# Performance work log

Hardware: AMD Instinct MI355X
Metric: run time of the kernel (lower is better)

## Reference

```python
import math
import jax, jax.numpy as jnp
from jax import lax
import numpy as np

D_MODEL = 1024
BATCH = 2
SEQ = 8192
DEPTH = 4

N_HEADS_A = 4
HD_A = 64
WIDTH_A = N_HEADS_A * 2 * HD_A
DIL_PAIRS = ((128, 1), (512, 4), (2048, 16))
N_DIL = len(DIL_PAIRS)
N_HEADS_B = 4
HD_B = 128
WIDTH_B = N_HEADS_B * HD_B
SSM_GROUP = 16
SSM_STATE = 64
WIDTH_C = 512
N_GROUPS_C = WIDTH_C // SSM_GROUP
N_BRANCHES = 3
A_QK_COLS = 2 * N_HEADS_A * HD_A
B_QKV_COLS = N_DIL * N_HEADS_B * HD_B
IN_SIZES = (A_QK_COLS, A_QK_COLS, WIDTH_A, B_QKV_COLS, B_QKV_COLS, B_QKV_COLS, WIDTH_C, N_BRANCHES * D_MODEL)
IN_COLS = sum(IN_SIZES)
D_FF = 2816
CONV_WIDTH = 3
ROPE_THETA = 500000.0
ROPE_FRACTION = 4
Q_BLOCK = 128
EPS = 1e-6


def rms_norm(x, g):
    xf = x.astype(jnp.float32)
    y = xf * lax.rsqrt(jnp.mean(xf * xf, axis=-1, keepdims=True) + EPS)
    return (y * g.astype(jnp.float32)).astype(x.dtype)


def rope_tables(positions, head_dim):
    rot = head_dim // ROPE_FRACTION
    inv = ROPE_THETA ** (-jnp.arange(0, rot, 2, dtype=jnp.float32) / rot)
    ang = positions.astype(jnp.float32)[..., None] * inv
    return jnp.cos(ang)[:, :, None, :], jnp.sin(ang)[:, :, None, :]


def apply_rope(x, cos, sin):
    half = cos.shape[-1]
    x1 = x[..., :half].astype(jnp.float32)
    x2 = x[..., half:2 * half].astype(jnp.float32)
    rot = jnp.concatenate([x1 * cos - x2 * sin, x2 * cos + x1 * sin], axis=-1).astype(x.dtype)
    return jnp.concatenate([rot, x[..., 2 * half:]], axis=-1)


def diff_attention(q, k, v, lam):
    bsz, s_len, h2, d = q.shape
    n_h = h2 // 2
    nb = s_len // Q_BLOCK
    scale = 1.0 / math.sqrt(d)
    qb = q.reshape(bsz, nb, Q_BLOCK, h2, d).transpose(1, 0, 2, 3, 4)
    starts = jnp.arange(nb) * Q_BLOCK
    kpos = jnp.arange(s_len)

    def one_block(args):
        qblk, st = args
        s = jnp.einsum('bqhd,bkhd->bhqk', qblk, k, preferred_element_type=jnp.float32) * scale
        mask = kpos[None, :] <= (st + jnp.arange(Q_BLOCK))[:, None]
        p = jax.nn.softmax(jnp.where(mask, s, -jnp.inf), axis=-1)
        p = p.reshape(bsz, n_h, 2, Q_BLOCK, s_len)
        a = p[:, :, 0] - lam * p[:, :, 1]
        return jnp.einsum('bhqk,bkhe->bqhe', a.astype(v.dtype), v)

    out = lax.map(one_block, (qb, starts))
    return out.transpose(1, 0, 2, 3, 4).reshape(bsz, s_len, n_h, 2 * d)


def dilated_window_attention(q, k, v, window, dilation):
    bsz, s_len, n_h, hd = q.shape
    blk = window // dilation
    unit = blk * dilation
    s_pad = -(-s_len // unit) * unit
    nb = s_pad // unit
    scale = 1.0 / math.sqrt(hd)

    def to_blocks(t):
        t = jnp.pad(t, ((0, 0), (0, s_pad - s_len), (0, 0), (0, 0)))
        return t.reshape(bsz, nb, blk, dilation, n_h, hd)

    qb, kb, vb = to_blocks(q), to_blocks(k), to_blocks(v)
    prev = lambda t: jnp.concatenate([jnp.zeros_like(t[:, :1]), t[:, :-1]], axis=1)
    kk = jnp.concatenate([prev(kb), kb], axis=2)
    vv = jnp.concatenate([prev(vb), vb], axis=2)
    s = jnp.einsum('bnqrhd,bnkrhd->bnrhqk', qb, kk, preferred_element_type=jnp.float32) * scale
    i = jnp.arange(blk)[:, None] + blk
    j = jnp.arange(2 * blk)[None, :]
    rel = i - j
    band = (rel >= 0) & (rel <= blk)
    has_prev = jnp.arange(nb)[:, None, None] > 0
    valid = band[None] & (has_prev | (j >= blk)[None])
    s = jnp.where(valid[None, :, None, None], s, -jnp.inf)
    m = jnp.max(s, axis=-1, keepdims=True)
    p = jnp.exp(s - m)
    den = jnp.sum(p, axis=-1, keepdims=True)
    o = jnp.einsum('bnrhqk,bnkrhd->bnqrhd', (p / den).astype(v.dtype), vv)
    lse = (m + jnp.log(den))[..., 0]
    o = o.reshape(bsz, s_pad, n_h, hd)[:, :s_len]
    lse = lse.transpose(0, 1, 4, 2, 3).reshape(bsz, s_pad, n_h)[:, :s_len]
    return o, lse


def _complex_scan_combine(e1, e2):
    a1r, a1i, b1r, b1i = e1
    a2r, a2i, b2r, b2i = e2
    return (a2r * a1r - a2i * a1i,
            a2r * a1i + a2i * a1r,
            a2r * b1r - a2i * b1i + b2r,
            a2r * b1i + a2i * b1r + b2i)


def s5_branch(u, a_re, a_im, log_dt, b_re, b_im, c_re, c_im, d_skip, w_glu, b_glu):
    bsz, s_len, _ = u.shape
    f32 = jnp.float32
    uf = u.astype(f32)
    ug = uf.reshape(bsz, s_len, N_GROUPS_C, SSM_GROUP)
    a_re, a_im = a_re.astype(f32), a_im.astype(f32)
    dt = jnp.exp(log_dt.astype(f32))[:, None]
    mag = jnp.exp(a_re * dt)
    lb_re, lb_im = mag * jnp.cos(a_im * dt), mag * jnp.sin(a_im * dt)
    n_re, n_im = lb_re - 1.0, lb_im
    den = a_re * a_re + a_im * a_im
    f_re = (n_re * a_re + n_im * a_im) / den
    f_im = (n_im * a_re - n_re * a_im) / den
    b_re, b_im = b_re.astype(f32), b_im.astype(f32)
    bb_re = f_re[..., None] * b_re - f_im[..., None] * b_im
    bb_im = f_re[..., None] * b_im + f_im[..., None] * b_re
    bu_re = jnp.einsum('gpc,bsgc->bsgp', bb_re, ug)
    bu_im = jnp.einsum('gpc,bsgc->bsgp', bb_im, ug)
    la_re = jnp.broadcast_to(lb_re, bu_re.shape)
    la_im = jnp.broadcast_to(lb_im, bu_re.shape)
    _, _, x_re, x_im = lax.associative_scan(_complex_scan_combine, (la_re, la_im, bu_re, bu_im), axis=1)
    y = (jnp.einsum('gcp,bsgp->bsgc', c_re.astype(f32), x_re)
         - jnp.einsum('gcp,bsgp->bsgc', c_im.astype(f32), x_im))
    y = y.reshape(bsz, s_len, WIDTH_C) + d_skip.astype(f32) * uf
    z = jax.nn.gelu(y).astype(u.dtype)
    return z * jax.nn.sigmoid(z @ w_glu + b_glu)


def conv_ffn(h, w_up, conv_w, conv_b, w_down):
    a, b = jnp.split(h @ w_up, 2, axis=-1)
    s_len = a.shape[1]
    ap = jnp.pad(a, ((0, 0), (CONV_WIDTH - 1, 0), (0, 0)))
    a = conv_b + sum(conv_w[j] * ap[:, j:j + s_len] for j in range(CONV_WIDTH))
    return (jax.nn.silu(a) * b) @ w_down


def setup_inputs(seed: int = 0) -> dict:
    key = jax.random.key(seed)
    ks = iter(jax.random.split(key, 40))
    f32 = jnp.float32
    L = DEPTH
    nrm = lambda shape, scale: scale * jax.random.normal(next(ks), shape, f32)
    gain = lambda shape: 1.0 + 0.02 * jax.random.normal(next(ks), shape, f32)
    state_idx = jnp.arange(SSM_STATE, dtype=f32)
    return {
        "x": jax.random.normal(next(ks), (BATCH, SEQ, D_MODEL), f32),
        "positions": jnp.broadcast_to(jnp.arange(SEQ, dtype=jnp.int32), (BATCH, SEQ)),
        "attn_norm_g": gain((L, D_MODEL)),
        "w_in": nrm((L, D_MODEL, IN_COLS), D_MODEL ** -0.5),
        "b_gate": nrm((L, N_BRANCHES * D_MODEL), 0.01),
        "qn_a": gain((L, HD_A)),
        "kn_a": gain((L, HD_A)),
        "lam_q1": nrm((L, HD_A), 0.1),
        "lam_k1": nrm((L, HD_A), 0.1),
        "lam_q2": nrm((L, HD_A), 0.1),
        "lam_k2": nrm((L, HD_A), 0.1),
        "subln_g": gain((L, 2 * HD_A)),
        "w_br_a": nrm((L, WIDTH_A, D_MODEL), WIDTH_A ** -0.5),
        "qn_b": gain((L, HD_B)),
        "kn_b": gain((L, HD_B)),
        "w_br_b": nrm((L, WIDTH_B, D_MODEL), WIDTH_B ** -0.5),
        "ssm_a_re": -0.5 + nrm((L, N_GROUPS_C, SSM_STATE), 0.01),
        "ssm_a_im": jnp.pi * state_idx + nrm((L, N_GROUPS_C, SSM_STATE), 0.01),
        "ssm_log_dt": jax.random.uniform(next(ks), (L, N_GROUPS_C), f32, math.log(1e-3), math.log(1e-1)),
        "ssm_b_re": nrm((L, N_GROUPS_C, SSM_STATE, SSM_GROUP), (2 * SSM_GROUP) ** -0.5),
        "ssm_b_im": nrm((L, N_GROUPS_C, SSM_STATE, SSM_GROUP), (2 * SSM_GROUP) ** -0.5),
        "ssm_c_re": nrm((L, N_GROUPS_C, SSM_GROUP, SSM_STATE), (2 * SSM_STATE) ** -0.5),
        "ssm_c_im": nrm((L, N_GROUPS_C, SSM_GROUP, SSM_STATE), (2 * SSM_STATE) ** -0.5),
        "ssm_d": nrm((L, WIDTH_C), 1.0),
        "w_glu": nrm((L, WIDTH_C, WIDTH_C), WIDTH_C ** -0.5),
        "b_glu": nrm((L, WIDTH_C), 0.01),
        "w_br_c": nrm((L, WIDTH_C, D_MODEL), WIDTH_C ** -0.5),
        "w_out": nrm((L, D_MODEL, D_MODEL), D_MODEL ** -0.5),
        "ffn_norm_g": gain((L, D_MODEL)),
        "w_up": nrm((L, D_MODEL, 2 * D_FF), D_MODEL ** -0.5),
        "conv_w": nrm((L, CONV_WIDTH, D_FF), CONV_WIDTH ** -0.5),
        "conv_b": nrm((L, D_FF), 0.01),
        "w_down": nrm((L, D_FF, D_MODEL), D_FF ** -0.5),
    }


def reference(x, positions, attn_norm_g, w_in, b_gate, qn_a, kn_a, lam_q1, lam_k1, lam_q2, lam_k2,
              subln_g, w_br_a, qn_b, kn_b, w_br_b, ssm_a_re, ssm_a_im, ssm_log_dt, ssm_b_re, ssm_b_im,
              ssm_c_re, ssm_c_im, ssm_d, w_glu, b_glu, w_br_c, w_out, ffn_norm_g, w_up, conv_w, conv_b,
              w_down):
    bsz, s_len, _ = x.shape
    split_idx = np.cumsum(IN_SIZES)[:-1].tolist()
    cos_a, sin_a = rope_tables(positions, HD_A)
    cos_b, sin_b = rope_tables(positions, HD_B)
    for l in range(DEPTH):
        h = rms_norm(x, attn_norm_g[l])
        proj = h @ w_in[l]
        a_q, a_k, a_v, b_q, b_k, b_v, c_u, gates = jnp.split(proj, split_idx, axis=-1)

        qa = apply_rope(rms_norm(a_q.reshape(bsz, s_len, 2 * N_HEADS_A, HD_A), qn_a[l]), cos_a, sin_a)
        ka = apply_rope(rms_norm(a_k.reshape(bsz, s_len, 2 * N_HEADS_A, HD_A), kn_a[l]), cos_a, sin_a)
        va = a_v.reshape(bsz, s_len, N_HEADS_A, 2 * HD_A)
        lam_init = 0.8 - 0.6 * math.exp(-0.3 * l)
        lam = (jnp.exp(jnp.sum(lam_q1[l].astype(jnp.float32) * lam_k1[l].astype(jnp.float32)))
               - jnp.exp(jnp.sum(lam_q2[l].astype(jnp.float32) * lam_k2[l].astype(jnp.float32)))
               + lam_init)
        oa = diff_attention(qa, ka, va, lam)
# ... rest of the reference not shown
```

## Files before the change

### kernel.hip

```cpp
#include <hip/hip_runtime.h>
#include <hip/hip_cooperative_groups.h>
#include <cstdio>
#include <cstdint>
namespace pg8 {
#define PG8_LAS __attribute__((address_space(3)))
typedef unsigned short bf16_t;
typedef short bf16x8 __attribute__((ext_vector_type(8)));
typedef float f32x4 __attribute__((ext_vector_type(4)));
typedef unsigned u32x4 __attribute__((ext_vector_type(4)));
constexpr int BM = 256, BK = 64, HALF = 128, HTB = HALF * BK * 2  , STAGE_BYTES = 8 * HTB, NXCD = 8, WGM = 8;

__host__ __device__ __forceinline__ int lds_byte(int r, int c) { const int st = (r >> 4) * 2 + (c >> 5), rr = r & 15, cc = c & 31, ob = rr * 64 + cc * 2; return st * 1024 + (ob ^ (((ob >> 9) & 1) << 5)); }
__host__ __device__ __forceinline__ void stage_rc(int b, int& R, int& C) { const int st = b / 1024, sb = b % 1024, swz = sb ^ (((sb >> 9) & 1) << 5); R = (st >> 1) * 16 + swz / 64; C = (st & 1) * 32 + (swz % 64) / 2; }
__host__ __device__ __forceinline__ int perm32(int rho) { const int n = rho >> 4, i = rho & 15; return 8 * (i >> 2) + 4 * n + (i & 3); }


typedef unsigned u32x2 __attribute__((ext_vector_type(2)));
struct Unit { int pm, pn, g; };
struct Gemm { const char* A; const char* Bt; int K; int a_row, a_c16, a_kt; };

struct StaticOrder {
    int nM, nN, nwg, G, c; size_t ta, tb;
    __device__ void init(int M, int N, int G_, int c_, size_t ta_, size_t tb_) { nM = M / BM; nN = N / BM; nwg = nM * nN; G = G_; c = c_; ta = ta_; tb = tb_; }
    __device__ void init_tiles(int nM_, int nN_, int G_, int c_, size_t ta_, size_t tb_) { nM = nM_; nN = nN_; nwg = nM * nN; G = G_; c = c_; ta = ta_; tb = tb_; }
// ... 757 lines not shown
}
__device__ __forceinline__ int inproj_col(int n) {
    const int pn = n >> 8, p = n & 255, bj = p >> 7, wc = (p >> 5) & 3, fq = (p >> 3) & 3, j = p & 7;
    if (pn < 4) { const int d = bj ? 32 + 8 * fq + j : (j < 2 ? 2 * fq + j : (j < 4 ? 8 + 2 * fq + (j - 2) : 16 + 4 * fq + (j - 4))); return pn * 256 + wc * 64 + d; }
    if (pn >= 6 && pn < 18) { const int head = wc >> 1, w = wc & 1; const int d = w ? 64 + 32 * bj + 8 * fq + j : (bj ? 32 + 8 * fq + j : (j < 4 ? 4 * fq + j : 16 + 4 * fq + (j - 4))); return pn * 256 + head * 128 + d; }
    return n;
}
__device__ __forceinline__ int srccol(int mapid, int n) {
    if (mapid == 1) return inproj_col(n);
    if (mapid == 2) { const int pn = n >> 8, p = n & 255; return (p >> 7) * DFF + pn * 128 + (p & 127); }
    return n;
}
__device__ __forceinline__ void transpose_item(const float* W, int K, int N, bf16* WT, int mapid, LAS float* scr, int item, int lane, int ldw = 0, int koff = 0) {
    if (ldw == 0) ldw = K;
    const int nblk = N / 32, kb = item / nblk, nb = item % nblk, k0 = 64 * kb, n0 = 32 * nb;
    const int sc = srccol(mapid, n0 + (lane & 31));
    float tv[32];
#pragma unroll
    for (int i = 0; i < 32; ++i) tv[i] = W[(size_t)(k0 + 2 * i + (lane >> 5)) * N + sc];
#pragma unroll
    for (int i = 0; i < 32; ++i) scr[(2 * i + (lane >> 5)) * 33 + (lane & 31)] = tv[i];
    asm volatile("s_waitcnt lgkmcnt(0)" ::: "memory");
    const int c = lane & 7;
#pragma unroll
    for (int j = 0; j < 4; ++j) { const int n = (lane >> 3) + 8 * j; const LAS float* s = scr + (8 * c) * 33 + n;
        u32x4 o; o.x = cvt_pk_bf16(s[0 * 33], s[1 * 33]); o.y = cvt_pk_bf16(s[2 * 33], s[3 * 33]); o.z = cvt_pk_bf16(s[4 * 33], s[5 * 33]); o.w = cvt_pk_bf16(s[6 * 33], s[7 * 33]);
        *(u32x4*)(WT + (size_t)(n0 + n) * ldw + koff + k0 + 8 * c) = o; }
    asm volatile("s_waitcnt lgkmcnt(0)" ::: "memory");
}
__device__ __forceinline__ void rms_row(const float* xrow, const float* g, bf16* orow, float* ssq4, int lane) {
    const f32x4* xr = (const f32x4*)xrow + lane; const f32x4* gr = (const f32x4*)g + lane;
    f32x4 v[4]; float s = 0.f;
#pragma unroll
    for (int j = 0; j < 4; ++j) { v[j] = xr[64 * j]; s += (v[j].x * v[j].x + v[j].y * v[j].y) + (v[j].z * v[j].z + v[j].w * v[j].w); }
    const float tot = wave_sum(s, lane);
    if (lane < 4) ssq4[lane] = (lane == 0) ? tot : 0.f;
    u32x2* o8 = (u32x2*)orow + lane;
#pragma unroll
    for (int j = 0; j < 4; ++j) { const f32x4 gg = gr[64 * j]; u32x2 w; w.x = cvt_pk_bf16(v[j].x * gg.x, v[j].y * gg.y); w.y = cvt_pk_bf16(v[j].z * gg.z, v[j].w * gg.w); o8[64 * j] = w; }
}

#define XB_TMO      128
#define XB_XCNT(j)  (256  + 64 * (j))
#define XB_XSUB(j)  (1280 + 64 * (j))
#define XB_XGEN(j)  (2304 + 64 * (j))
#define XB_TOP      3328
#define XB_TOPGEN   3392
#define XCD_BAR_WORDS 3456
#define XB_SPIN_CAP (1u << 18)

__device__ __forceinline__ unsigned xb_ld(unsigned* p)              { return __hip_atomic_load(p, __ATOMIC_RELAXED, __HIP_MEMORY_SCOPE_AGENT); }
__device__ __forceinline__ unsigned xb_add(unsigned* p, unsigned v) { return __hip_atomic_fetch_add(p, v, __ATOMIC_RELAXED, __HIP_MEMORY_SCOPE_AGENT); }
__device__ __forceinline__ unsigned xb_xcc_id() { return (unsigned)__builtin_amdgcn_s_getreg((3 << 11) | 20) & 0xFu; }
#define XB_SPIN(cond, bar) do { unsigned _sp = 0; while (cond) { __builtin_amdgcn_s_sleep(1); \
    if ((++_sp & 255u) == 0u) { if (xb_ld(&(bar)[XB_TMO])) break; if (_sp > XB_SPIN_CAP) { atomicAdd(&(bar)[XB_TMO], 1u); break; } } } } while (0)

struct XcdBarrier {
    unsigned* bar; unsigned x;
    volatile LAS unsigned* st;
};

__device__ __forceinline__ XcdBarrier xcd_barrier_post(unsigned* bar, volatile LAS unsigned* st) {
    XcdBarrier b; b.bar = bar; b.x = xb_xcc_id(); b.st = st;
    if (threadIdx.x == 0) (void)xb_add(&bar[XB_XCNT(b.x)], 1u);
    return b;
}
__device__ __forceinline__ void xcd_barrier_complete(unsigned* bar, unsigned x, unsigned& nloc, unsigned& nx) {
    const unsigned G = gridDim.x * gridDim.y * gridDim.z;
    unsigned sum, cnt, mine, sp = 0u;
    for (;;) {
        sum = 0u; cnt = 0u; mine = 0u;
#pragma unroll
        for (unsigned j = 0; j < 16; ++j) { const unsigned c = xb_ld(&bar[XB_XCNT(j)]); sum += c; cnt += (c > 0u) ? 1u : 0u; mine = (j == x) ? c : mine; }
        if (sum == G) break;
        __builtin_amdgcn_s_sleep(1);
        if ((++sp & 255u) == 0u) { if (xb_ld(&bar[XB_TMO])) break; if (sp > XB_SPIN_CAP) { atomicAdd(&bar[XB_TMO], 1u); break; } }
    }
    nloc = mine > 0u ? mine : 1u; nx = cnt > 0u ? cnt : 1u;
}

__device__ __forceinline__ void xcd_barrier(const XcdBarrier& b) {
    asm volatile("s_waitcnt vmcnt(0)" ::: "memory");
    __syncthreads();
    if (threadIdx.x == 0) {
        unsigned* bar = b.bar;
        __builtin_amdgcn_s_waitcnt(0);
        unsigned nloc = b.st[0], nx = b.st[1];
        if (nloc == 0u) { xcd_barrier_complete(bar, b.x, nloc, nx); b.st[0] = nloc; b.st[1] = nx; }
        const unsigned old = xb_add(&bar[XB_XSUB(b.x)], 1u);
        const unsigned gen = old / nloc;
        if (old + 1u == (gen + 1u) * nloc) {
            __builtin_amdgcn_fence(__ATOMIC_RELEASE, "agent");
            asm volatile("s_waitcnt vmcnt(0)" ::: "memory");
            const unsigned og = xb_add(&bar[XB_TOP], 1u);
            const unsigned tg = og / nx;
            if (og + 1u == (tg + 1u) * nx) xb_add(&bar[XB_TOPGEN], 1u);
            else XB_SPIN(xb_ld(&bar[XB_TOPGEN]) == tg, bar);
            __builtin_amdgcn_fence(__ATOMIC_ACQUIRE, "agent");
            xb_add(&bar[XB_XGEN(b.x)], 1u);
            asm volatile("s_waitcnt vmcnt(0)" ::: "memory");
        } else {
            XB_SPIN(xb_ld(&bar[XB_XGEN(b.x)]) == gen, bar);
            __builtin_amdgcn_fence(__ATOMIC_ACQUIRE, "agent");
            asm volatile("s_waitcnt vmcnt(0)" ::: "memory");
        }
    }
    __syncthreads();
}

__device__ __forceinline__ void ssm_build(int g, const float* a_re, const float* a_im, const float* log_dt, const float* b_re, const float* b_im, const float* c_re, const float* c_im,
                                          bf16* W1, bf16* W2, float* L32, LAS float* sm, int tid, int half) {
    LAS float* pw_re = sm; LAS float* pw_im = sm + 2112; LAS float* bb_re = sm + 4224; LAS float* bb_im = sm + 5248; LAS float* cc_re = sm + 6272; LAS float* cc_im = sm + 7296; LAS float* kern = sm + 8320;
    const float dt = expf(log_dt[g]);
    for (int idx = tid; idx < 33 * 64; idx += 512) { const int tau = idx >> 6, p = idx & 63; const float are = a_re[g * 64 + p], aim = a_im[g * 64 + p];
        const float mag = expf(are * dt * (float)tau); float s, c; sincosf(aim * dt * (float)tau, &s, &c); pw_re[idx] = mag * c; pw_im[idx] = mag * s; }
    __syncthreads();
    for (int idx = tid; idx < 1024; idx += 512) { const int p = idx >> 4; const float are = a_re[g * 64 + p], aim = a_im[g * 64 + p];
        const float nre = pw_re[64 + p] - 1.0f, nim = pw_im[64 + p], den = are * are + aim * aim;
        const float fre = (nre * are + nim * aim) / den, fim = (nim * are - nre * aim) / den;
        const float br = b_re[(size_t)g * 1024 + idx], bi = b_im[(size_t)g * 1024 + idx];
        bb_re[idx] = fre * br - fim * bi; bb_im[idx] = fre * bi + fim * br;
        cc_re[idx] = c_re[(size_t)g * 1024 + idx]; cc_im[idx] = c_im[(size_t)g * 1024 + idx]; }
    __syncthreads();
    for (int idx = tid; idx < 8192; idx += 512) { const int tau = idx >> 8, c = (idx >> 4) & 15, c2 = idx & 15; float acc = 0.f;
        for (int p = 0; p < 64; ++p) { const float cr = cc_re[c * 64 + p], ci = cc_im[c * 64 + p], pr = pw_re[tau * 64 + p], pi = pw_im[tau * 64 + p];
            const float xr = cr * pr - ci * pi, xi = cr * pi + ci * pr; acc += xr * bb_re[p * 16 + c2] - xi * bb_im[p * 16 + c2]; }
        kern[idx] = acc; }
    __syncthreads();
    bf16* W1g = W1 + (size_t)g * 768 * 512; bf16* W2g = W2 + (size_t)g * 512 * 128;
    for (int idx = tid + half * (768 * 32); idx < (half + 1) * (768 * 32); idx += 512) { const int n = idx >> 6, q = idx & 63, s = q >> 1, c0 = (q & 1) * 8; float v[8];
        if (n < 512) { const int t = n >> 4, c = n & 15;
#pragma unroll
            for (int j = 0; j < 8; ++j) v[j] = (s <= t) ? kern[(t - s) * 256 + c * 16 + c0 + j] : 0.f; }
        else if (n < 640) { const int e = n - 512, p = e & 63; const float pr = pw_re[(31 - s) * 64 + p], pi = pw_im[(31 - s) * 64 + p];
#pragma unroll
            for (int j = 0; j < 8; ++j) { const float br = bb_re[p * 16 + c0 + j], bi = bb_im[p * 16 + c0 + j]; v[j] = (e < 64) ? (pr * br - pi * bi) : (pr * bi + pi * br); } }
        else {
#pragma unroll
            for (int j = 0; j < 8; ++j) v[j] = 0.f; }
        u32x4 o; o.x = cvt_pk_bf16(v[0], v[1]); o.y = cvt_pk_bf16(v[2], v[3]); o.z = cvt_pk_bf16(v[4], v[5]); o.w = cvt_pk_bf16(v[6], v[7]);
        *(u32x4*)(W1g + (size_t)n * 512 + q * 8) = o; }
    for (int idx = tid + half * 4096; idx < (half + 1) * 4096; idx += 512) { const int n = idx >> 4, q = idx & 15, t = n >> 4, c = n & 15; float v[8];
#pragma unroll
        for (int j = 0; j < 8; ++j) { const int k = q * 8 + j, p = k & 63; const float cr = cc_re[c * 64 + p], ci = cc_im[c * 64 + p], pr = pw_re[(t + 1) * 64 + p], pi = pw_im[(t + 1) * 64 + p];
            v[j] = (k < 64) ? (cr * pr - ci * pi) : -(cr * pi + ci * pr); }
        u32x4 o; o.x = cvt_pk_bf16(v[0], v[1]); o.y = cvt_pk_bf16(v[2], v[3]); o.z = cvt_pk_bf16(v[4], v[5]); o.w = cvt_pk_bf16(v[6], v[7]);
        *(u32x4*)(W2g + (size_t)n * 128 + q * 8) = o; }
    if (half == 0 && tid < 64) { L32[(g * 64 + tid) * 2] = pw_re[32 * 64 + tid]; L32[(g * 64 + tid) * 2 + 1] = pw_im[32 * 64 + tid]; }
    __syncthreads();
}

constexpr int KSTR = 272, VSTR = 528, DIL_VT_OFF = 256 * KSTR;
struct DilRegs { u32x4 k[8], v[8]; bf16x8 q[4]; };
__device__ __forceinline__ void dil_load(int it, const bf16* qb, const bf16* kb, const bf16* vb, DilRegs& R, int tid) {
    const int lane = tid & 63, w = __builtin_amdgcn_readfirstlane(tid >> 6), fr = lane & 15, fq = lane >> 4;
    const int b = it / 768; int r = it % 768; const int g = r >> 8; r &= 255; const int h = r >> 6, blk = r & 63;
    const int dl = 2 * g, dil = 1 << dl, res = blk & (dil - 1), n = blk >> dl;
    const size_t tokbase = (size_t)b * SEQ; const int colbase = g * 512 + h * 128;
#pragma unroll
    for (int i = 0; i < 8; ++i) { const int p = tid + 512 * i, row = p >> 4, c16 = p & 15; const int tk = ((n - 1) * 128 + row) * dil + res; const bool ok = (n > 0 || row >= 128);
        const size_t off = (tokbase + (ok ? tk : 0)) * 1536 + colbase + c16 * 8;
        const u32x4 kk = *(const u32x4*)(kb + off), vv = *(const u32x4*)(vb + off);
        R.k[i] = ok ? kk : (u32x4){0u, 0u, 0u, 0u}; R.v[i] = ok ? vv : (u32x4){0u, 0u, 0u, 0u}; }
    const int qtok = (n * 128 + 16 * w + fr) * dil + res;
#pragma unroll
    for (int kk = 0; kk < 4; ++kk) R.q[kk] = *(const bf16x8*)(qb + (tokbase + qtok) * 1536 + colbase + 32 * kk + 8 * fq);
}
__device__ __forceinline__ void dil_stage(const DilRegs& R, LAS unsigned char* L, int tid) {
    LAS unsigned char* Ks = L; LAS unsigned char* Vt = L + DIL_VT_OFF;
#pragma unroll
    for (int i = 0; i < 8; ++i) { const int p = tid + 512 * i, row = p >> 4, c16 = p & 15;
        *(LAS u32x4*)(Ks + row * KSTR + c16 * 16) = R.k[i];
        const u32x4 v = R.v[i]; LAS unsigned char* d = Vt + (c16 * 8) * VSTR + ((row ^ (c16 << 2)) * 2);
        *(LAS unsigned short*)(d + 0 * VSTR) = (unsigned short)(v.x & 0xffffu); *(LAS unsigned short*)(d + 1 * VSTR) = (unsigned short)(v.x >> 16);
        *(LAS unsigned short*)(d + 2 * VSTR) = (unsigned short)(v.y & 0xffffu); *(LAS unsigned short*)(d + 3 * VSTR) = (unsigned short)(v.y >> 16);
        *(LAS unsigned short*)(d + 4 * VSTR) = (unsigned short)(v.z & 0xffffu); *(LAS unsigned short*)(d + 5 * VSTR) = (unsigned short)(v.z >> 16);
        *(LAS unsigned short*)(d + 6 * VSTR) = (unsigned short)(v.w & 0xffffu); *(LAS unsigned short*)(d + 7 * VSTR) = (unsigned short)(v.w >> 16); }
}
__device__ __forceinline__ void dil_compute(int it, const bf16x8 (&qf)[4], bf16* og, float* lse, LAS unsigned char* L, int tid) {
    const int lane = tid & 63, w = __builtin_amdgcn_readfirstlane(tid >> 6), fr = lane & 15, fq = lane >> 4;
    const int b = it / 768; int r = it % 768; const int g = r >> 8; r &= 255; const int h = r >> 6, blk = r & 63;
    const int dl = 2 * g, dil = 1 << dl, res = blk & (dil - 1), n = blk >> dl;
    const size_t tokbase = (size_t)b * SEQ;
    LAS unsigned char* Ks = L; LAS unsigned char* Vt = L + DIL_VT_OFF;
    const int qtok = (n * 128 + 16 * w + fr) * dil + res;
    f32x4 s[9];
#pragma unroll
    for (int bb = 0; bb < 9; ++bb) { s[bb] = (f32x4){0.f, 0.f, 0.f, 0.f};
#pragma unroll
        for (int kk = 0; kk < 4; ++kk) { const bf16x8 kf = *(const LAS bf16x8*)(Ks + (16 * (w + bb) + fr) * KSTR + (32 * kk + 8 * fq) * 2);
            s[bb] = __builtin_amdgcn_mfma_f32_16x16x32_bf16(kf, qf[kk], s[bb], 0, 0, 0); } }
    const int qi = 16 * w + fr; float mx = -INFINITY;
#pragma unroll
    for (int bb = 0; bb < 9; ++bb)
#pragma unroll
        for (int i = 0; i < 4; ++i) { const int j = 16 * (w + bb) + 4 * fq + i; const bool ok = (j >= qi) && (j <= qi + 128) && (n > 0 || j >= 128);
            s[bb][i] = ok ? s[bb][i] : -INFINITY; mx = fmaxf(mx, s[bb][i]); }
    mx = fmaxf(mx, shx(mx, 16, lane)); mx = fmaxf(mx, shx(mx, 32, lane));
    float sum = 0.f;
#pragma unroll
    for (int bb = 0; bb < 9; ++bb)
#pragma unroll
        for (int i = 0; i < 4; ++i) { const float p = __builtin_amdgcn_exp2f(s[bb][i] - mx); s[bb][i] = p; sum += p; }
    sum += shx(sum, 16, lane); sum += shx(sum, 32, lane);
    f32x4 o[8];
#pragma unroll
    for (int db = 0; db < 8; ++db) o[db] = (f32x4){0.f, 0.f, 0.f, 0.f};
#pragma unroll
    for (int pr = 0; pr < 5; ++pr) { const int bA = pr < 4 ? 2 * pr : 7, bB = pr < 4 ? 2 * pr + 1 : 8;
        u32x4 pw; pw.x = pr < 4 ? cvt_pk_bf16(s[bA][0], s[bA][1]) : 0u; pw.y = pr < 4 ? cvt_pk_bf16(s[bA][2], s[bA][3]) : 0u; pw.z = cvt_pk_bf16(s[bB][0], s[bB][1]); pw.w = cvt_pk_bf16(s[bB][2], s[bB][3]);
        const bf16x8 pf = __builtin_bit_cast(bf16x8, pw);
#pragma unroll
        for (int db = 0; db < 8; ++db) { const LAS unsigned char* vr = Vt + (16 * db + fr) * VSTR;
            const int swz = ((2 * db + (fr >> 3)) & 15) << 2;
            const u32x2 va = *(const LAS u32x2*)(vr + ((16 * (w + bA) + 4 * fq) ^ swz) * 2), vc = *(const LAS u32x2*)(vr + ((16 * (w + bB) + 4 * fq) ^ swz) * 2);
            u32x4 vv; vv.x = va.x; vv.y = va.y; vv.z = vc.x; vv.w = vc.y;
            o[db] = __builtin_amdgcn_mfma_f32_16x16x32_bf16(__builtin_bit_cast(bf16x8, vv), pf, o[db], 0, 0, 0); } }
    const float inv = 1.0f / sum; const size_t orow = (size_t)g * M + tokbase + qtok;
#pragma unroll
    for (int db = 0; db < 8; ++db) { u32x2 w2; w2.x = cvt_pk_bf16(o[db][0] * inv, o[db][1] * inv); w2.y = cvt_pk_bf16(o[db][2] * inv, o[db][3] * inv);
        *(u32x2*)(og + orow * 512 + h * 128 + 16 * db + 4 * fq) = w2; }
    if (fq == 0) lse[orow * 4 + h] = (mx + __builtin_amdgcn_logf(sum)) * 0.6931471805599453f;
}

#define Wt_in ((bf16*)(ws + WS_WIN))
#define Wt_bra ((bf16*)(ws + WS_WBRA))
#define Wt_brb ((bf16*)(ws + WS_WBRB))
#define Wt_brc ((bf16*)(ws + WS_WBRC))
#define Wt_glu ((bf16*)(ws + WS_WGLU))
#define Wt_out ((bf16*)(ws + WS_WOUT))
#define Wt_up ((bf16*)(ws + WS_WUP))
#define Wt_down ((bf16*)(ws + WS_WDOWN))
#define Wt_s1 ((bf16*)(ws + WS_WS1))
#define Wt_s2 ((bf16*)(ws + WS_WS2))
#define L32 ((float*)(ws + WS_L32))
#define ropeA ((float*)(ws + WS_ROPEA))
#define ropeB ((float*)(ws + WS_ROPEB))
#define X ((float*)(ws + WS_X))
#define H ((bf16*)(ws + WS_H))
#define QA ((bf16*)(ws + WS_QA))
#define KA ((bf16*)(ws + WS_KA))
#define VA ((bf16*)(ws + WS_VA))
#define QB ((bf16*)(ws + WS_QB))
#define KB ((bf16*)(ws + WS_KB))
#define VB ((bf16*)(ws + WS_VB))
#define CU ((bf16*)(ws + WS_CU))
#define GATES ((bf16*)(ws + WS_GATES))
#define O16 ((bf16*)(ws + WS_O16))
#define OG ((bf16*)(ws + WS_OG))
#define LSE ((float*)(ws + WS_LSE))
#define OA ((bf16*)(ws + WS_OA))
#define OABC ((bf16*)(ws + WS_QB))
#define SSQ ((float*)(ws + WS_SSQ))
#define Y ((bf16*)(ws + WS_Y))
#define EB ((float*)(ws + WS_E))
#define CARRY ((bf16*)(ws + WS_CARRY))
#define Z ((bf16*)(ws + WS_Z))
#define OC ((bf16*)(ws + WS_OC))
#define OB ((bf16*)(ws + WS_OB))
#define MF ((float*)(ws + WS_MF))
#define MB ((bf16*)(ws + WS_MB))
#define FA ((bf16*)(ws + WS_FA))
#define FB ((bf16*)(ws + WS_FB))
#define ACT ((bf16*)(ws + WS_ACT))
__device__ __forceinline__ void scan_item(int b, int g, int pg, int lane, const float* L32_, const float* EB_, bf16* CARRY_) {
    const int p = pg * 4 + (lane & 3), seg = lane >> 2;
    const float lr = L32_[(g * 64 + p) * 2], li = L32_[(g * 64 + p) * 2 + 1];
    float er[16], ei[16];
#pragma unroll
    for (int j = 0; j < 16; ++j) { const float* e = EB_ + ((size_t)g * 512 + b * 256 + seg * 16 + j) * 128 + p; er[j] = e[0]; ei[j] = e[64]; }
    float sr = 0.f, si = 0.f;
#pragma unroll
    for (int j = 0; j < 16; ++j) { const float nr = lr * sr - li * si + er[j], ni = lr * si + li * sr + ei[j]; sr = nr; si = ni; }
    float pr = lr, pi = li;
#pragma unroll
    for (int q = 0; q < 4; ++q) { const float nr = pr * pr - pi * pi, ni = 2.f * pr * pi; pr = nr; pi = ni; }
#pragma unroll
    for (int d = 1; d < 16; d <<= 1) {
        const int src = (lane - 4 * d) & 63;
        const float qr = __int_as_float(__builtin_amdgcn_ds_bpermute(src << 2, __float_as_int(sr))), qi = __int_as_float(__builtin_amdgcn_ds_bpermute(src << 2, __float_as_int(si)));
        if (seg >= d) { sr += pr * qr - pi * qi; si += pr * qi + pi * qr; }
        const float nr = pr * pr - pi * pi, ni = 2.f * pr * pi; pr = nr; pi = ni;
    }
    float cr = __int_as_float(__builtin_amdgcn_ds_bpermute(((lane - 4) & 63) << 2, __float_as_int(sr))), ci = __int_as_float(__builtin_amdgcn_ds_bpermute(((lane - 4) & 63) << 2, __float_as_int(si)));
    if (seg == 0) { cr = 0.f; ci = 0.f; }
#pragma unroll
    for (int j = 0; j < 16; ++j) { bf16* c = CARRY_ + ((size_t)g * 512 + b * 256 + seg * 16 + j) * 128 + p;
        c[0] = (bf16)(cvt_pk_bf16(cr, 0.f) & 0xffffu); c[64] = (bf16)(cvt_pk_bf16(ci, 0.f) & 0xffffu);
        const float nr = lr * cr - li * ci + er[j], ni = lr * ci + li * cr + ei[j]; cr = nr; ci = ni; }
}
#define CONV_EARLY(LL, GWX, NGWX) CONV_EARLY_R(LL, GWX, NGWX, 0, 1 << 30)
#define CONV_EARLY_R(LL, GWX, NGWX, IT0, IT1) do { LAS float* scr = (LAS float*)(L + wave * 16384); \
        constexpr int I_IN = 16 * 304, I_BR = 8 * 32, I_GLU = 8 * 16, I_OUT = 16 * 32; constexpr int NIT = I_IN + 3 * I_BR + I_GLU + I_OUT; \
        for (int it = (IT0) + (GWX); it < NIT && it < (IT1); it += (NGWX)) { int r = it; \
            if (r < I_IN) { transpose_item(INF(3) + (size_t)(LL) * 1024 * INC, 1024, INC, Wt_in, 1, scr, r, lane); continue; } r -= I_IN; \
            if (r < I_BR) { transpose_item(INF(12) + (size_t)(LL) * 512 * 1024, 512, 1024, Wt_bra, 0, scr, r, lane, 1536, 0); continue; } r -= I_BR; \
            if (r < I_BR) { transpose_item(INF(15) + (size_t)(LL) * 512 * 1024, 512, 1024, Wt_bra, 0, scr, r, lane, 1536, 512); continue; } r -= I_BR; \
            if (r < I_BR) { transpose_item(INF(26) + (size_t)(LL) * 512 * 1024, 512, 1024, Wt_bra, 0, scr, r, lane, 1536, 1024); continue; } r -= I_BR; \
            if (r < I_GLU) { transpose_item(INF(24) + (size_t)(LL) * 512 * 512, 512, 512, Wt_glu, 0, scr, r, lane); continue; } r -= I_GLU; \
            transpose_item(INF(27) + (size_t)(LL) * 1024 * 1024, 1024, 1024, Wt_out, 0, scr, r, lane); } } while (0)
#define CONV_LATE(LL, GWX, NGWX) do { LAS float* scr = (LAS float*)(L + wave * 16384); \
        constexpr int I_UP = 16 * 176, I_DOWN = 44 * 32; \
        for (int it = (GWX); it < I_UP + I_DOWN; it += (NGWX)) { \
            if (it < I_UP) transpose_item(INF(29) + (size_t)(LL) * 1024 * 2 * DFF, 1024, 2 * DFF, Wt_up, 2, scr, it, lane); \
            else transpose_item(INF(32) + (size_t)(LL) * DFF * 1024, DFF, 1024, Wt_down, 0, scr, it - I_UP, lane); } } while (0)
#define SSM_BUILD(LL, GG, HH) ssm_build((GG), INF(16) + (LL) * 2048, INF(17) + (LL) * 2048, INF(18) + (LL) * 32, INF(19) + (size_t)(LL) * 32768, INF(20) + (size_t)(LL) * 32768, INF(21) + (size_t)(LL) * 32768, INF(22) + (size_t)(LL) * 32768, Wt_s1, Wt_s2, L32, (LAS float*)L, tid, (HH))
__global__ void __launch_bounds__(NWAVES * 64, 2) fwd(Args args) {
    extern __shared__ __attribute__((aligned(16))) unsigned char lds[];
    cg::grid_group grid = cg::this_grid();
    LAS unsigned char* L = (LAS unsigned char*)lds;
#if USE_XBAR
    if (threadIdx.x < 2) ((volatile LAS unsigned*)(L + XBST_OFF))[threadIdx.x] = 0u;
    __syncthreads();
    (void)xcd_barrier_post((unsigned*)(args.ws + WS_CTL), (volatile LAS unsigned*)(L + XBST_OFF));
    grid.sync();
#endif
#define INF(k) ((const float*)args.in[(k) + zz])
    for (int it2 = args.ph_lo * 2; it2 < args.ph_hi * 2; ++it2) {
        const int ph = it2 >> 1; const int l = ph / NPH, k = ph % NPH;
        if ((it2 & 1) && !((RPT >> k) & 1)) continue;
        int zz; asm volatile("s_mov_b32 %0, 0" : "=s"(zz));
        unsigned char* const ws = args.ws + zz;
        const int G = (int)gridDim.x + zz, bx = (int)blockIdx.x + zz, vcu = (G % 8 == 0) ? (bx % 8) * (G / 8) + bx / 8 : bx; const int NGW = G * NWAVES;
#define PHASE_IDS int tid = threadIdx.x; asm volatile("" : "+v"(tid)); const int lane = tid & 63, wave = __builtin_amdgcn_readfirstlane(tid >> 6); const int gw = vcu * NWAVES + wave; (void)lane; (void)gw;
        const float* xin = (l == 0) ? INF(0) : X;
        if (k == 0 && l == 0 && (PHMASK & 1)) {
            PHASE_IDS
            if (vcu < 64) SSM_BUILD(0, vcu >> 1, vcu & 1);
            CONV_EARLY(0, gw, NGW);
            if (l == 0) {
                const int* pos = (const int*)args.in[1 + zz];
                for (int idx = (vcu * 512 + tid); idx < M * 8; idx += G * 512) { const int m = idx >> 3, i = idx & 7; const float inv = expf(-(float)(2 * i) / 16.0f * 13.122363377404328f);
                    float s, c; sincosf((float)pos[m] * inv, &s, &c); ropeA[idx * 2] = c; ropeA[idx * 2 + 1] = s; }
                for (int idx = (vcu * 512 + tid); idx < M * 16; idx += G * 512) { const int m = idx >> 4, i = idx & 15; const float inv = expf(-(float)(2 * i) / 32.0f * 13.122363377404328f);
                    float s, c; sincosf((float)pos[m] * inv, &s, &c); ropeB[idx * 2] = c; ropeB[idx * 2 + 1] = s; }
            }
            if (l == 0) for (int m = gw; m < M; m += NGW) rms_row(xin + (size_t)m * 1024, INF(2) + l * 1024, H + (size_t)m * 1024, SSQ + (size_t)m * 4, lane);
        } else if (k == 1 && (PHMASK & (1 << 1))) {
            pg8::Gemm g{(const char*)H, (const char*)Wt_in, 1024, 2048, 32, 128};
            pg8::StaticOrder S; S.init(M, INC, G, bx, (size_t)256 * 2048, (size_t)256 * 1024 * 2);
            pg8::EpiInProj E{QA, KA, VA, QB, KB, VB, CU, GATES, INF(5) + l * 64, INF(6) + l * 64, INF(13) + l * 128, INF(14) + l * 128, INF(4) + l * 3072, ropeA, ropeB, (LAS float*)(L + XCH_OFF), SSQ};
            pg8::gemm_phase<pg8::EpiInProj, pg8::StaticOrder, true, true>(L, g, S, E);
            if (bx >= 128) { PHASE_IDS for (int rep_ = 0; rep_ <= CONVREP; ++rep_) CONV_LATE(l, (bx - 128) * NWAVES + wave, 128 * NWAVES); }
        } else if (k == 2 && (PHMASK & (1 << 2))) {
            PHASE_IDS
            {
                const attn_body::AttnTensors AT{(const attn_body::bf16*)QA, (const attn_body::bf16*)KA, (const attn_body::bf16*)VA, (attn_body::bf16*)O16};
                const attn_body::StaticOrder S(G, bx);
                for (int rep_ = 0; rep_ <= ATTREP; ++rep_) attn_body::attn_phase<attn_body::StaticOrder>((char*)lds, AT, S);
            }
            __syncthreads();
            for (int rep = 0; rep <= DILREP; ++rep) {
                const bool clsA = vcu >= 192, clsB = !clsA && (vcu % 3) == 2;
                const int dbase = clsA ? 768 + (vcu - 192) : (clsB ? 1280 + vcu / 3 : (vcu / 3) * 2 + (vcu % 3)), dstep = (clsA || clsB) ? 64 : 128, dend = clsA ? 1280 : (clsB ? 1536 : 768);
                DilRegs R; dil_load(dbase, QB, KB, VB, R, tid);
                for (int it = dbase; it < dend; it += dstep) {
                    dil_stage(R, L, tid);
                    bf16x8 qf[4];
#pragma unroll
                    for (int kk = 0; kk < 4; ++kk) qf[kk] = R.q[kk];
                    __syncthreads();
                    if (it + dstep < dend) dil_load(it + dstep, QB, KB, VB, R, tid);
                    dil_compute(it, qf, OG, LSE, L, tid);
                    __syncthreads();
                }
            }
            {
                pg8::Gemm g{(const char*)CU, (const char*)Wt_s1, 512, 1024, 32, 128};
                pg8::GroupOrder S; S.init(2, 3, G, vcu, (size_t)256 * 1024, (size_t)256 * 512 * 2, (size_t)16384 * 16 * 2, (size_t)768 * 512 * 2);
                pg8::EpiSsm1 E{Y, EB};
                pg8::gemm_phase<pg8::EpiSsm1, pg8::GroupOrder, true, true>(L, g, S, E);
                if (vcu < 192 && (vcu % 3) == 2) {
                    asm volatile("s_waitcnt vmcnt(0)" ::: "memory"); __syncthreads();
                    for (int pg = wave; pg < 16; pg += NWAVES) scan_item((vcu % 6) / 3, vcu / 6, pg, lane, L32, EB, CARRY);
                }
            }
        } else if (k == 3 && (PHMASK & (1 << 3))) {
            PHASE_IDS
            {
                const float lam_init = 0.8f - 0.6f * expf(-0.3f * (float)l);
                const float d1 = wave_sum(INF(7)[l * 64 + lane] * INF(8)[l * 64 + lane], lane), d2 = wave_sum(INF(9)[l * 64 + lane] * INF(10)[l * 64 + lane], lane);
                const float lam = expf(d1) - expf(d2) + lam_init;
                const int head = lane >> 4, e8 = (lane & 15) * 8;
                f32x4 sg0 = *(const f32x4*)(INF(11) + l * 128 + e8), sg1 = *(const f32x4*)(INF(11) + l * 128 + e8 + 4);
                sg0 *= (1.0f - lam_init); sg1 *= (1.0f - lam_init);
                const int CSPLIT = 4864;
                const int half_ = (bx < 128) ? 0 : 1, gwh = (bx & 127) * NWAVES + wave;
                for (int m = (half_ ? CSPLIT : 0) + gwh; m < (half_ ? M : CSPLIT); m += 128 * NWAVES) {
                    f32x4 a0, a1, b0, b1; unpack8(*(const u32x4*)(O16 + (size_t)m * 1024 + head * 256 + e8), a0, a1); unpack8(*(const u32x4*)(O16 + (size_t)m * 1024 + head * 256 + 128 + e8), b0, b1);
                    a0 -= lam * b0; a1 -= lam * b1;
                    float ss = 0.f;
#pragma unroll
                    for (int e = 0; e < 4; ++e) ss += a0[e] * a0[e] + a1[e] * a1[e];
                    ss += shx(ss, 1, lane); ss += shx(ss, 2, lane); ss += shx(ss, 4, lane); ss += shx(ss, 8, lane);
                    const float rs = __builtin_amdgcn_rsqf(ss * (1.0f / 128.0f) + 1e-6f);
                    *(u32x4*)(OABC + (size_t)m * 1536 + head * 128 + e8) = pack8(a0 * rs * sg0, a1 * rs * sg1);
                    const float l0 = LSE[((size_t)0 * M + m) * 4 + head], l1 = LSE[((size_t)1 * M + m) * 4 + head], l2 = LSE[((size_t)2 * M + m) * 4 + head];
                    const float lm = fmaxf(l0, fmaxf(l1, l2)); const float w0 = __expf(l0 - lm), w1 = __expf(l1 - lm), w2 = __expf(l2 - lm); const float wi = 1.0f / (w0 + w1 + w2);
                    f32x4 p0, p1, q0, q1, r0, r1;
                    unpack8(*(const u32x4*)(OG + ((size_t)0 * M + m) * 512 + head * 128 + e8), p0, p1); unpack8(*(const u32x4*)(OG + ((size_t)1 * M + m) * 512 + head * 128 + e8), q0, q1);
                    unpack8(*(const u32x4*)(OG + ((size_t)2 * M + m) * 512 + head * 128 + e8), r0, r1);
                    p0 = (p0 * w0 + q0 * w1 + r0 * w2) * wi; p1 = (p1 * w0 + q1 * w1 + r1 * w2) * wi;
                    *(u32x4*)(OABC + (size_t)m * 1536 + 512 + head * 128 + e8) = pack8(p0, p1);
                }
            }
            {
                pg8::Gemm g{(const char*)CARRY, (const char*)Wt_s2, 128, 256, 32, 128};
                pg8::GroupOrder S; S.init(2, 2, G, bx, (size_t)256 * 256, (size_t)256 * 128 * 2, (size_t)512 * 128 * 2, (size_t)512 * 128 * 2);
                pg8::EpiSsm2 E{Y, CU, INF(23) + l * 512, Z};
                pg8::gemm_phase<pg8::EpiSsm2, pg8::GroupOrder, true, true>(L, g, S, E);
            }
        } else if (k == 4 && (PHMASK & (1 << 4))) {
            pg8::Gemm g{(const char*)CARRY, (const char*)Wt_s2, 128, 8192, 32, 128};
            pg8::GroupOrder S; S.init(2, 2, G, bx, (size_t)256 * 8192, (size_t)256 * 128 * 2, 256, (size_t)512 * 128 * 2);
            pg8::EpiSsm2 E{Y, CU, INF(23) + l * 512, Z};
            pg8::gemm_phase<pg8::EpiSsm2, pg8::GroupOrder, true, true>(L, g, S, E);
        } else if (k == 5 && (PHMASK & (1 << 5))) {
            pg8::Gemm g{(const char*)Z, (const char*)Wt_glu, 512, 1024, 32, 128};
            pg8::StaticOrder S; S.init(M, 512, G, bx, (size_t)256 * 1024, (size_t)256 * 512 * 2);
            pg8::EpiGlu E{Z, INF(25) + l * 512, OABC + 1024, 1536};
            pg8::gemm_phase<pg8::EpiGlu, pg8::StaticOrder, true, true>(L, g, S, E);
            if (bx >= 128 && l + 1 < DEPTH) { PHASE_IDS
                if (bx < 192) SSM_BUILD(l + 1, (bx - 128) >> 1, (bx - 128) & 1); else CONV_EARLY_R(l + 1, (bx - 192) * NWAVES + wave, 64 * NWAVES, 0, 1536); }
        } else if (k == 6 && (PHMASK & (1 << 6))) {
            pg8::Gemm g{(const char*)OABC, (const char*)Wt_bra, 1536, 3072, 32, 128};
            pg8::StaticOrder S; S.init(M, 1024, G, bx, (size_t)256 * 3072, (size_t)256 * 1536 * 2);
            pg8::EpiMergeF E{GATES, MB};
            pg8::gemm_phase<pg8::EpiMergeF, pg8::StaticOrder, true, true>(L, g, S, E);
        } else if (k == 7 && (PHMASK & (1 << 7))) {
            pg8::Gemm g{(const char*)MB, (const char*)Wt_out, 1024, 2048, 32, 128};
            pg8::StaticOrder S; S.init(M, 1024, G, bx, (size_t)256 * 2048, (size_t)256 * 1024 * 2);
            if ((RPT & 0x80) && !(it2 & 1)) { pg8::EpiResid E{xin, (float*)(ws + WS_OG)}; pg8::gemm_phase<pg8::EpiResid, pg8::StaticOrder, true, true>(L, g, S, E); } else {
            pg8::EpiResidN E{xin, X, INF(28) + l * 1024, H, SSQ, (LAS float*)(L + XCH_OFF)};
            pg8::gemm_phase<pg8::EpiResidN, pg8::StaticOrder, true, true>(L, g, S, E); }
        } else if (k == 8 && (PHMASK & (1 << 8))) {
            PHASE_IDS
        } else if (k == 9 && (PHMASK & (1 << 9))) {
            pg8::Gemm g{(const char*)H - 2 * 2048, (const char*)Wt_up, 1024, 2048, 32, 128};
            pg8::StaticOrder S; S.init_tiles(65, 22, G, bx, (size_t)254 * 2048, (size_t)256 * 1024 * 2);
            pg8::EpiUpConv E{ACT, SSQ, INF(30) + (size_t)l * 3 * DFF, INF(31) + (size_t)l * DFF, (LAS float*)(L + XCH_OFF)};
            pg8::gemm_phase<pg8::EpiUpConv, pg8::StaticOrder, true, true>(L, g, S, E);
            if (bx >= 150 && l + 1 < DEPTH) { PHASE_IDS for (int rep_ = 0; rep_ <= CONVREP; ++rep_) { CONV_EARLY_R(l + 1, (bx - 150) * NWAVES + wave, 106 * NWAVES, 1536, 1 << 30); } }
        } else if (k == 10 && (PHMASK & (1 << 10))) {
            PHASE_IDS
            const float* cw = INF(30) + (size_t)l * 3 * DFF; const float* cb = INF(31) + (size_t)l * DFF;
            for (int it = vcu * 512 + tid; it < 2048 * 352; it += G * 512) {
                const int cc = it % 352, rr = it / 352, t0 = rr * 8, col = cc * 8;
                u32x4 ra[10], rb[8];
                const bool first = (t0 & (SEQ - 1)) == 0;
                ra[0] = first ? (u32x4){0u, 0u, 0u, 0u} : *(const u32x4*)(FA + (size_t)(t0 - 2) * DFF + col);
                ra[1] = first ? (u32x4){0u, 0u, 0u, 0u} : *(const u32x4*)(FA + (size_t)(t0 - 1) * DFF + col);
#pragma unroll
                for (int t = 0; t < 8; ++t) { ra[t + 2] = *(const u32x4*)(FA + (size_t)(t0 + t) * DFF + col); rb[t] = *(const u32x4*)(FB + (size_t)(t0 + t) * DFF + col); }
                const f32x4 w0a = *(const f32x4*)(cw + col), w0b = *(const f32x4*)(cw + col + 4), w1a = *(const f32x4*)(cw + DFF + col), w1b = *(const f32x4*)(cw + DFF + col + 4);
                const f32x4 w2a = *(const f32x4*)(cw + 2 * DFF + col), w2b = *(const f32x4*)(cw + 2 * DFF + col + 4), ba = *(const f32x4*)(cb + col), bb = *(const f32x4*)(cb + col + 4);
                f32x4 h2a, h2b, h1a, h1b; unpack8(ra[0], h2a, h2b); unpack8(ra[1], h1a, h1b);
#pragma unroll
                for (int t = 0; t < 8; ++t) {
                    f32x4 ca, cb2, ga, gb; unpack8(ra[t + 2], ca, cb2); unpack8(rb[t], ga, gb);
                    f32x4 va = ba + w0a * h2a + w1a * h1a + w2a * ca, vb2 = bb + w0b * h2b + w1b * h1b + w2b * cb2;
#pragma unroll
                    for (int e = 0; e < 4; ++e) { va[e] = va[e] * pg8::sigmoidf_(va[e]) * ga[e]; vb2[e] = vb2[e] * pg8::sigmoidf_(vb2[e]) * gb[e]; }
                    *(u32x4*)(ACT + (size_t)(t0 + t) * DFF + col) = pack8(va, vb2);
                    h2a = h1a; h2b = h1b; h1a = ca; h1b = cb2;
                }
            }
        } else if (k == 11 && (PHMASK & (1 << 11))) {
            pg8::Gemm g{(const char*)ACT, (const char*)Wt_down, DFF, 2 * DFF, 32, 128};
            pg8::StaticOrder S; S.init(M, 1024, G, bx, (size_t)256 * 2 * DFF, (size_t)256 * DFF * 2);
            if ((RPT & 0x800) && !(it2 & 1)) { pg8::EpiResid E{X, (float*)(ws + WS_OG)}; pg8::gemm_phase<pg8::EpiResid, pg8::StaticOrder, true, true>(L, g, S, E); }
            else if (l == DEPTH - 1) { pg8::EpiResid E{X, args.out + zz}; pg8::gemm_phase<pg8::EpiResid, pg8::StaticOrder, true, true>(L, g, S, E); }
            else { pg8::EpiResidN E{X, X, INF(2) + (l + 1) * 1024, H, SSQ, (LAS float*)(L + XCH_OFF)}; pg8::gemm_phase<pg8::EpiResidN, pg8::StaticOrder, true, true>(L, g, S, E); }
        }
        if (k == 4 || k == 8 || k == 10 || (k == 0 && l > 0)) continue;
        if (it2 + 2 < args.ph_hi * 2 || (RPT != 0 && it2 + 1 < args.ph_hi * 2)) for (int xs = 0; xs <= XSEAM; ++xs) {
#if SEAM_FENCES
            __builtin_amdgcn_fence(__ATOMIC_RELEASE, "agent"); asm volatile("s_waitcnt vmcnt(0) lgkmcnt(0)" ::: "memory");
            grid.sync();
            __builtin_amdgcn_fence(__ATOMIC_ACQUIRE, "agent"); asm volatile("s_waitcnt vmcnt(0) lgkmcnt(0)" ::: "memory");
            __syncthreads();
#elif USE_XBAR
            { XcdBarrier xb_; xb_.bar = (unsigned*)(ws + WS_CTL); xb_.x = xb_xcc_id(); xb_.st = (volatile LAS unsigned*)(L + XBST_OFF); xcd_barrier(xb_); }
#else
            grid.sync();
#endif
        }
    }
#undef INF
}

extern "C" void kernel_launch(void* const* d_in, const int* in_sizes, int n_in, void* d_out, int out_size, void* d_ws, size_t ws_size, hipStream_t stream) {
    static int grid = 0;
    if (grid == 0) {
        if (n_in != 33 || in_sizes[0] != M * DMODEL || out_size != M * DMODEL || ws_size < WS_TOTAL) { fprintf(stderr, "kernel_launch: unexpected shapes/workspace (n_in %d, ws %zu < %zu)\n", n_in, ws_size, (size_t)WS_END); grid = -1; return; }
        int dev = 0, cus = 0, per_cu = 0;
        if (hipGetDevice(&dev) != hipSuccess || hipDeviceGetAttribute(&cus, hipDeviceAttributeMultiprocessorCount, dev) != hipSuccess) { grid = -1; return; }
        if (hipFuncSetAttribute((const void*)fwd, hipFuncAttributeMaxDynamicSharedMemorySize, LDS_BYTES) != hipSuccess) { fprintf(stderr, "kernel_launch: hipFuncSetAttribute failed\n"); grid = -1; return; }
        if (hipOccupancyMaxActiveBlocksPerMultiprocessor(&per_cu, (const void*)fwd, NWAVES * 64, LDS_BYTES) != hipSuccess || per_cu < 1) per_cu = 1;
        (void)hipGetLastError();
        grid = cus;
    }
    if (grid < 0) return;
    if (hipMemsetAsync((char*)d_ws + WS_CTL, 0, CTL_BYTES, stream) != hipSuccess) { fprintf(stderr, "kernel_launch: memset of the barrier words failed\n"); return; }
    Args a{};
    for (int i = 0; i < 33; ++i) a.in[i] = d_in[i];
    a.out = (float*)d_out; a.ws = (unsigned char*)d_ws; a.ph_lo = 0; a.ph_hi = DEPTH * NPH;
    void* kargs[] = {&a};
    hipError_t e = hipLaunchCooperativeKernel((const void*)fwd, dim3(grid), dim3(NWAVES * 64), kargs, LDS_BYTES, stream);
    if (e != hipSuccess) fprintf(stderr, "kernel_launch: cooperative launch failed: %s (grid %d)\n", hipGetErrorString(e), grid);
}
```

Measured before the change: 5.591 ms.

## Pair adjacent dilated-attention blocks to reuse overlapping K/V tiles in LDS

Dilated window attention work items are regrouped into pairs of consecutive query blocks of the same residue class. The second block of each pair reuses the half of the 256-row K/V window already in LDS and loads and stages only the new 128 rows. Row indices are XOR-flipped by 128 so the ring buffer lines up. This cuts global loads and LDS stores for K/V by about a quarter, at the cost of more index arithmetic and a work schedule with a different per-CU item count.

```diff
diff --git a/kernel.hip b/kernel.hip
--- a/kernel.hip
+++ b/kernel.hip
@@ -933,13 +933,13 @@
 
 constexpr int KSTR = 272, VSTR = 528, DIL_VT_OFF = 256 * KSTR;
 struct DilRegs { u32x4 k[8], v[8]; bf16x8 q[4]; };
-__device__ __forceinline__ void dil_load(int it, const bf16* qb, const bf16* kb, const bf16* vb, DilRegs& R, int tid) {
+__device__ __forceinline__ void dil_load(int it, const bf16* qb, const bf16* kb, const bf16* vb, DilRegs& R, int tid, int cont) {
     const int lane = tid & 63, w = __builtin_amdgcn_readfirstlane(tid >> 6), fr = lane & 15, fq = lane >> 4;
     const int b = it / 768; int r = it % 768; const int g = r >> 8; r &= 255; const int h = r >> 6, blk = r & 63;
     const int dl = 2 * g, dil = 1 << dl, res = blk & (dil - 1), n = blk >> dl;
     const size_t tokbase = (size_t)b * SEQ; const int colbase = g * 512 + h * 128;
 #pragma unroll
-    for (int i = 0; i < 8; ++i) { const int p = tid + 512 * i, row = p >> 4, c16 = p & 15; const int tk = ((n - 1) * 128 + row) * dil + res; const bool ok = (n > 0 || row >= 128);
+    for (int i = 0; i < 8; ++i) if (!cont || i >= 4) { const int p = tid + 512 * i, row = p >> 4, c16 = p & 15; const int tk = ((n - 1) * 128 + row) * dil + res; const bool ok = (n > 0 || row >= 128);
         const size_t off = (tokbase + (ok ? tk : 0)) * 1536 + colbase + c16 * 8;
         const u32x4 kk = *(const u32x4*)(kb + off), vv = *(const u32x4*)(vb + off);
         R.k[i] = ok ? kk : (u32x4){0u, 0u, 0u, 0u}; R.v[i] = ok ? vv : (u32x4){0u, 0u, 0u, 0u}; }
@@ -947,10 +947,10 @@
 #pragma unroll
     for (int kk = 0; kk < 4; ++kk) R.q[kk] = *(const bf16x8*)(qb + (tokbase + qtok) * 1536 + colbase + 32 * kk + 8 * fq);
 }
-__device__ __forceinline__ void dil_stage(const DilRegs& R, LAS unsigned char* L, int tid) {
+__device__ __forceinline__ void dil_stage(const DilRegs& R, LAS unsigned char* L, int tid, int flip, int cont) {
     LAS unsigned char* Ks = L; LAS unsigned char* Vt = L + DIL_VT_OFF;
 #pragma unroll
-    for (int i = 0; i < 8; ++i) { const int p = tid + 512 * i, row = p >> 4, c16 = p & 15;
+    for (int i = 0; i < 8; ++i) if (!cont || i >= 4) { const int p = tid + 512 * i, row = (p >> 4) ^ flip, c16 = p & 15;
         *(LAS u32x4*)(Ks + row * KSTR + c16 * 16) = R.k[i];
         const u32x4 v = R.v[i]; LAS unsigned char* d = Vt + (c16 * 8) * VSTR + ((row ^ (c16 << 2)) * 2);
         *(LAS unsigned short*)(d + 0 * VSTR) = (unsigned short)(v.x & 0xffffu); *(LAS unsigned short*)(d + 1 * VSTR) = (unsigned short)(v.x >> 16);
@@ -958,7 +958,7 @@
         *(LAS unsigned short*)(d + 4 * VSTR) = (unsigned short)(v.z & 0xffffu); *(LAS unsigned short*)(d + 5 * VSTR) = (unsigned short)(v.z >> 16);
         *(LAS unsigned short*)(d + 6 * VSTR) = (unsigned short)(v.w & 0xffffu); *(LAS unsigned short*)(d + 7 * VSTR) = (unsigned short)(v.w >> 16); }
 }
-__device__ __forceinline__ void dil_compute(int it, const bf16x8 (&qf)[4], bf16* og, float* lse, LAS unsigned char* L, int tid) {
+__device__ __forceinline__ void dil_compute(int it, const bf16x8 (&qf)[4], bf16* og, float* lse, LAS unsigned char* L, int tid, int flip) {
     const int lane = tid & 63, w = __builtin_amdgcn_readfirstlane(tid >> 6), fr = lane & 15, fq = lane >> 4;
     const int b = it / 768; int r = it % 768; const int g = r >> 8; r &= 255; const int h = r >> 6, blk = r & 63;
     const int dl = 2 * g, dil = 1 << dl, res = blk & (dil - 1), n = blk >> dl;
@@ -969,7 +969,7 @@
 #pragma unroll
     for (int bb = 0; bb < 9; ++bb) { s[bb] = (f32x4){0.f, 0.f, 0.f, 0.f};
 #pragma unroll
-        for (int kk = 0; kk < 4; ++kk) { const bf16x8 kf = *(const LAS bf16x8*)(Ks + (16 * (w + bb) + fr) * KSTR + (32 * kk + 8 * fq) * 2);
+        for (int kk = 0; kk < 4; ++kk) { const bf16x8 kf = *(const LAS bf16x8*)(Ks + ((16 * (w + bb) + fr) ^ flip) * KSTR + (32 * kk + 8 * fq) * 2);
             s[bb] = __builtin_amdgcn_mfma_f32_16x16x32_bf16(kf, qf[kk], s[bb], 0, 0, 0); } }
     const int qi = 16 * w + fr; float mx = -INFINITY;
 #pragma unroll
@@ -993,7 +993,7 @@
         const bf16x8 pf = __builtin_bit_cast(bf16x8, pw);
 #pragma unroll
         for (int db = 0; db < 8; ++db) { const LAS unsigned char* vr = Vt + (16 * db + fr) * VSTR;
-            const int swz = ((2 * db + (fr >> 3)) & 15) << 2;
+            const int swz = (((2 * db + (fr >> 3)) & 15) << 2) ^ flip;
             const u32x2 va = *(const LAS u32x2*)(vr + ((16 * (w + bA) + 4 * fq) ^ swz) * 2), vc = *(const LAS u32x2*)(vr + ((16 * (w + bB) + 4 * fq) ^ swz) * 2);
             u32x4 vv; vv.x = va.x; vv.y = va.y; vv.z = vc.x; vv.w = vc.y;
             o[db] = __builtin_amdgcn_mfma_f32_16x16x32_bf16(__builtin_bit_cast(bf16x8, vv), pf, o[db], 0, 0, 0); } }
@@ -1133,16 +1133,20 @@
             __syncthreads();
             for (int rep = 0; rep <= DILREP; ++rep) {
                 const bool clsA = vcu >= 192, clsB = !clsA && (vcu % 3) == 2;
-                const int dbase = clsA ? 768 + (vcu - 192) : (clsB ? 1280 + vcu / 3 : (vcu / 3) * 2 + (vcu % 3)), dstep = (clsA || clsB) ? 64 : 128, dend = clsA ? 1280 : (clsB ? 1536 : 768);
-                DilRegs R; dil_load(dbase, QB, KB, VB, R, tid);
-                for (int it = dbase; it < dend; it += dstep) {
-                    dil_stage(R, L, tid);
+                const int pbase = clsA ? 384 + (vcu - 192) : (clsB ? 640 + vcu / 3 : (vcu / 3) * 2 + (vcu % 3)), pstep = (clsA || clsB) ? 64 : 128, nitem = clsA ? 8 : (clsB ? 4 : 6);
+#define DIL_ITEM(s, IT) do { const int pid_ = pbase + ((s) >> 1) * pstep, b_ = pid_ / 384, r_ = pid_ % 384, g_ = r_ >> 7, h_ = (r_ >> 5) & 3, pb_ = r_ & 31, dl_ = 2 * g_; \
+        IT = b_ * 768 + g_ * 256 + h_ * 64 + ((((pb_ >> dl_) * 2 + ((s) & 1)) << dl_) | (pb_ & ((1 << dl_) - 1))); } while (0)
+                int it0_; DIL_ITEM(0, it0_);
+                DilRegs R; dil_load(it0_, QB, KB, VB, R, tid, 0);
+                for (int s = 0; s < nitem; ++s) {
+                    int it; DIL_ITEM(s, it); const int cont = s & 1, flip = cont ? 128 : 0;
+                    dil_stage(R, L, tid, flip, cont);
                     bf16x8 qf[4];
 #pragma unroll
                     for (int kk = 0; kk < 4; ++kk) qf[kk] = R.q[kk];
                     __syncthreads();
-                    if (it + dstep < dend) dil_load(it + dstep, QB, KB, VB, R, tid);
-                    dil_compute(it, qf, OG, LSE, L, tid);
+                    if (s + 1 < nitem) { int itn; DIL_ITEM(s + 1, itn); dil_load(itn, QB, KB, VB, R, tid, (s + 1) & 1); }
+                    dil_compute(it, qf, OG, LSE, L, tid, flip);
                     __syncthreads();
                 }
             }
```

Measured after the change: 5.559 ms. Within noise of the previous version (-0.6%).
